# Kernel tuning notes

Measured on AMD Instinct MI355X. Metric: run time of the kernel, lower is better.

The kernel has to match this reference:

```python
"""Hybrid bidirectional encoder block (one layer) applied to two request groups that share the same weights.

Block (sandwich-normalised, adaLN-conditioned, two sub-layers):
  token-mixing sub-layer: u = RMSNorm(h)*(1+scale1)+shift1 ; one combined input projection u @ w_in whose
    columns are split into [q | k | v | B | C | x_in | gate_attn | gate_conv];
    branch A: GQA (32 q heads, 8 kv heads, head_dim 128) with per-head RMS-normalised q/k and 2-D axial rotary
      (first 64 rotary dims <- row t // GRID_W, last 64 <- column t % GRID_W), bidirectional, swept in 128-query blocks;
    branch B: short gated conv y = B * dwconv3(C * x_in) (centred width-3 depthwise conv);
    merge: sigmoid(gate_attn) * A + sigmoid(gate_conv) * B  (both D_MODEL wide), then one output projection w_o;
    h += gate1 * RMSNorm_post(out)
  channel sub-layer: u2 = RMSNorm(h)*(1+scale2)+shift2 ; z = dwconv3(u2 @ w_up) ; SwiGLU ; @ w_down ;
    h += gate2 * RMSNorm_post(.)
  (shift, scale, gate) x 2 come from silu(c) @ w_ada + b_ada per sequence.

Inputs:  x_prompt (BATCH, SEQ, D_MODEL), x_sample (DEC_BATCH, DEC_SEQ, D_MODEL),
         c_prompt (BATCH, D_MODEL), c_sample (DEC_BATCH, D_MODEL), weights stacked over DEPTH.
Outputs: (y_prompt (BATCH, SEQ, D_MODEL), y_sample (DEC_BATCH, DEC_SEQ, D_MODEL)).
"""
import jax, jax.numpy as jnp
from jax import lax
import numpy as np

D_MODEL = 4096
BATCH = 8
SEQ = 2048
DEPTH = 1
DEC_BATCH = 1
DEC_SEQ = 8192

HEAD_DIM = 128
N_HEADS = D_MODEL // HEAD_DIM
N_KV_HEADS = N_HEADS // 4
GQA_GROUP = N_HEADS // N_KV_HEADS
Q_DIM = N_HEADS * HEAD_DIM
KV_DIM = N_KV_HEADS * HEAD_DIM
CONV_DIM = D_MODEL
CONV_WIDTH = 3
D_FF = 11008
GRID_W = 64
Q_BLOCK = 128
ROPE_THETA = 10000.0
AXIAL_DIM = HEAD_DIM // 2
NORM_EPS = 1e-6
IN_SIZES = [Q_DIM, KV_DIM, KV_DIM, CONV_DIM, CONV_DIM, CONV_DIM, D_MODEL, D_MODEL]
IN_COLS = int(sum(IN_SIZES))
IN_SPLITS = [int(v) for v in np.cumsum(IN_SIZES)[:-1]]


def rmsnorm(x, g):
    xf = x.astype(jnp.float32)
    y = xf * lax.rsqrt(jnp.mean(xf * xf, axis=-1, keepdims=True) + NORM_EPS)
    return (y * g.astype(jnp.float32)).astype(x.dtype)


def dwconv3(x, w, b):
    xp = jnp.pad(x, ((0, 0), (1, 1), (0, 0)))
    return xp[:, :-2] * w[0] + xp[:, 1:-1] * w[1] + xp[:, 2:] * w[2] + b


def axial_angles(seq_len, dtype):
    n_rows = seq_len // GRID_W
    rows = jnp.repeat(jnp.arange(n_rows, dtype=jnp.int32), GRID_W)
    cols = jnp.arange(seq_len, dtype=jnp.int32) - rows * GRID_W
    inv_freq = ROPE_THETA ** (-jnp.arange(0, AXIAL_DIM, 2, dtype=jnp.float32) / AXIAL_DIM)
    ang_r = rows.astype(jnp.float32)[:, None] * inv_freq[None, :]
    ang_c = cols.astype(jnp.float32)[:, None] * inv_freq[None, :]
    f = lambda a: (jnp.cos(a)[:, None, :].astype(dtype), jnp.sin(a)[:, None, :].astype(dtype))
    return f(ang_r), f(ang_c)


def rope_half(x, cos, sin):
    h = x.shape[-1] // 2
    x1, x2 = x[..., :h], x[..., h:]
    return jnp.concatenate([x1 * cos - x2 * sin, x2 * cos + x1 * sin], axis=-1)


def axial_rope(x, rc, cc):
    return jnp.concatenate([rope_half(x[..., :AXIAL_DIM], *rc), rope_half(x[..., AXIAL_DIM:], *cc)], axis=-1)


def block_attention(q, k, v):
    b, s = q.shape[0], q.shape[1]
    nb = s // Q_BLOCK
    qb = q.reshape(b, nb, Q_BLOCK, N_KV_HEADS, GQA_GROUP, HEAD_DIM).transpose(1, 0, 2, 3, 4, 5)
    scale = HEAD_DIM ** -0.5

    def one_block(q_blk):
        sc = jnp.einsum('bqkgd,bskd->bkgqs', q_blk, k).astype(jnp.float32) * scale
        p = jax.nn.softmax(sc, axis=-1).astype(v.dtype)
        return jnp.einsum('bkgqs,bskd->bqkgd', p, v)

    out = lax.map(one_block, qb)
    return out.transpose(1, 0, 2, 3, 4, 5).reshape(b, s, Q_DIM)


def encoder_layer(h, c, w_ada, b_ada, g_mix_pre, w_in, g_q, g_k, conv_w, conv_b, w_o, g_mix_post,
                  g_ffn_pre, w_up, ffn_conv_w, ffn_conv_b, w_down, g_ffn_post):
    b, s, _ = h.shape
    mod = jnp.einsum('bd,de->be', jax.nn.silu(c), w_ada) + b_ada
    sh1, sc1, gt1, sh2, sc2, gt2 = jnp.split(mod[:, None, :], 6, axis=-1)

    u = rmsnorm(h, g_mix_pre) * (1 + sc1) + sh1
    proj = jnp.einsum('bsd,de->bse', u, w_in)
    q, k, v, gb, gc, xin, ga_attn, ga_conv = jnp.split(proj, IN_SPLITS, axis=-1)
    q = rmsnorm(q.reshape(b, s, N_HEADS, HEAD_DIM), g_q)
    k = rmsnorm(k.reshape(b, s, N_KV_HEADS, HEAD_DIM), g_k)
    v = v.reshape(b, s, N_KV_HEADS, HEAD_DIM)
    rc, cc = axial_angles(s, h.dtype)
    q = axial_rope(q, rc, cc)
    k = axial_rope(k, rc, cc)
    attn = block_attention(q, k, v)
    conv = gb * dwconv3(gc * xin, conv_w, conv_b)
    merged = jax.nn.sigmoid(ga_attn) * attn + jax.nn.sigmoid(ga_conv) * conv
    out = jnp.einsum('bsd,de->bse', merged, w_o)
    h = h + gt1 * rmsnorm(out, g_mix_post)

    u2 = rmsnorm(h, g_ffn_pre) * (1 + sc2) + sh2
    z = dwconv3(jnp.einsum('bsd,df->bsf', u2, w_up), ffn_conv_w, ffn_conv_b)
    za, zb = jnp.split(z, 2, axis=-1)
    y = jnp.einsum('bsf,fd->bsd', jax.nn.silu(za) * zb, w_down)
    h = h + gt2 * rmsnorm(y, g_ffn_post)
    return h


def setup_inputs(seed: int = 0) -> dict:
    key = jax.random.key(seed)
    ks = jax.random.split(key, 20)
    nrm = lambda k, shape, s: jax.random.normal(k, shape, jnp.float32) * s
    gain = lambda k, shape: 1.0 + 0.05 * jax.random.normal(k, shape, jnp.float32)
    return {
        'x_prompt': nrm(ks[0], (BATCH, SEQ, D_MODEL), 1.0),
        'x_sample': nrm(ks[1], (DEC_BATCH, DEC_SEQ, D_MODEL), 1.0),
        'c_prompt': nrm(ks[2], (BATCH, D_MODEL), 1.0),
        'c_sample': nrm(ks[3], (DEC_BATCH, D_MODEL), 1.0),
        'w_ada': nrm(ks[4], (DEPTH, D_MODEL, 6 * D_MODEL), D_MODEL ** -0.5),
        'b_ada': nrm(ks[5], (DEPTH, 6 * D_MODEL), 0.02),
        'g_mix_pre': gain(ks[6], (DEPTH, D_MODEL)),
        'w_in': nrm(ks[7], (DEPTH, D_MODEL, IN_COLS), D_MODEL ** -0.5),
        'g_q': gain(ks[8], (DEPTH, HEAD_DIM)),
        'g_k': gain(ks[9], (DEPTH, HEAD_DIM)),
        'conv_w': nrm(ks[10], (DEPTH, CONV_WIDTH, CONV_DIM), CONV_WIDTH ** -0.5),
        'conv_b': nrm(ks[11], (DEPTH, CONV_DIM), 0.02),
        'w_o': nrm(ks[12], (DEPTH, D_MODEL, D_MODEL), D_MODEL ** -0.5),
        'g_mix_post': gain(ks[13], (DEPTH, D_MODEL)),
        'g_ffn_pre': gain(ks[14], (DEPTH, D_MODEL)),
        'w_up': nrm(ks[15], (DEPTH, D_MODEL, 2 * D_FF), D_MODEL ** -0.5),
        'ffn_conv_w': nrm(ks[16], (DEPTH, CONV_WIDTH, 2 * D_FF), CONV_WIDTH ** -0.5),
        'ffn_conv_b': nrm(ks[17], (DEPTH, 2 * D_FF), 0.02),
        'w_down': nrm(ks[18], (DEPTH, D_FF, D_MODEL), D_FF ** -0.5),
        'g_ffn_post': gain(ks[19], (DEPTH, D_MODEL)),
    }


def reference(x_prompt, x_sample, c_prompt, c_sample, w_ada, b_ada, g_mix_pre, w_in, g_q, g_k,
              conv_w, conv_b, w_o, g_mix_post, g_ffn_pre, w_up, ffn_conv_w, ffn_conv_b, w_down,
              g_ffn_post):
    hp = x_prompt
    hs = x_sample
    for l in range(DEPTH):
        p = (w_ada[l], b_ada[l], g_mix_pre[l], w_in[l], g_q[l], g_k[l], conv_w[l], conv_b[l], w_o[l],
             g_mix_post[l], g_ffn_pre[l], w_up[l], ffn_conv_w[l], ffn_conv_b[l], w_down[l], g_ffn_post[l])
        hp = encoder_layer(hp, c_prompt, *p)
        hs = encoder_layer(hs, c_sample, *p)
    y_prompt = hp
    y_sample = hs
    return (y_prompt, y_sample)
```

## Files before the change

### kernel.hip

```cpp
#include <hip/hip_runtime.h>
#include <cstdio>
#include <cstdint>
#include <type_traits>

#ifndef MK_PER_PHASE
#define MK_PER_PHASE 0
#endif

#define GAS __attribute__((address_space(1)))
#define LAS __attribute__((address_space(3)))
typedef unsigned short bf16;
typedef short bf16x8 __attribute__((ext_vector_type(8)));
typedef short s16x4 __attribute__((ext_vector_type(4)));
typedef float f32x4 __attribute__((ext_vector_type(4)));
typedef float f32x16 __attribute__((ext_vector_type(16)));
typedef unsigned u32x4 __attribute__((ext_vector_type(4)));
typedef unsigned u32x2 __attribute__((ext_vector_type(2)));
typedef int i32x4 __attribute__((ext_vector_type(4)));

constexpr int DM = 4096, MP = 16384, MS = 8192, MROWS = MP + MS;
constexpr int SEQP = 2048, SEQS = 8192, NSEQ = 9;
constexpr int NIN = 26624, NUP = 22016, DFF = 11008, KVD = 1024;
constexpr int NINA = 8192, NINB = 18432;
#ifndef UP_T8
// ... 583 lines not shown
        sum = 0u; cnt = 0u; mine = 0u;
#pragma unroll
        for (unsigned j = 0; j < 16; ++j) { const unsigned c = xb_ld(&bar[XB_XCNT(j)]); sum += c; cnt += (c > 0u) ? 1u : 0u; mine = (j == x) ? c : mine; }
        if (sum == G) break;
        __builtin_amdgcn_s_sleep(1);
        if ((++sp & 255u) == 0u) { if (xb_ld(&bar[XB_TMO])) break; if (sp > XB_SPIN_CAP) { atomicAdd(&bar[XB_TMO], 1u); break; } }
    }
    nloc = mine > 0u ? mine : 1u; nx = cnt > 0u ? cnt : 1u;
}
__device__ __forceinline__ void xcd_barrier(const XcdBarrier& b) {
    asm volatile("s_waitcnt vmcnt(0)" ::: "memory");
    __syncthreads();
    if (threadIdx.x == 0) {
        unsigned* bar = b.bar;
        __builtin_amdgcn_s_waitcnt(0);
        unsigned nloc = b.st[0], nx = b.st[1];
        if (nloc == 0u) { xcd_barrier_complete(bar, b.x, nloc, nx); b.st[0] = nloc; b.st[1] = nx; }
        const unsigned old = xb_add(&bar[XB_XSUB(b.x)], 1u);
        const unsigned gen = old / nloc;
        if (old + 1u == (gen + 1u) * nloc) {
            __builtin_amdgcn_fence(__ATOMIC_RELEASE, "agent");
            asm volatile("s_waitcnt vmcnt(0)" ::: "memory");
            const unsigned og = xb_add(&bar[XB_TOP], 1u);
            const unsigned tg = og / nx;
            if (og + 1u == (tg + 1u) * nx) xb_add(&bar[XB_TOPGEN], 1u);
            else XB_SPIN(xb_ld(&bar[XB_TOPGEN]) == tg, bar);
            __builtin_amdgcn_fence(__ATOMIC_ACQUIRE, "agent");
            xb_add(&bar[XB_XGEN(b.x)], 1u);
            asm volatile("s_waitcnt vmcnt(0)" ::: "memory");
        } else {
            XB_SPIN(xb_ld(&bar[XB_XGEN(b.x)]) == gen, bar);
            __builtin_amdgcn_fence(__ATOMIC_ACQUIRE, "agent");
            asm volatile("s_waitcnt vmcnt(0)" ::: "memory");
        }
    }
    __syncthreads();
}

struct Args {
    const float *xp, *xs, *cp, *cs, *w_ada, *b_ada, *g_mix_pre, *w_in, *g_q, *g_k, *conv_w, *conv_b, *w_o, *g_mix_post, *g_ffn_pre, *w_up, *ffn_conv_w, *ffn_conv_b, *w_down, *g_ffn_post;
    float* out; unsigned char* ws; int ph_lo, ph_hi;
};
struct Frame { LAS unsigned char* lds; int tid, lane, wave, vcu, G; };
typedef const Args __attribute__((address_space(4)))* ArgsP;
__device__ __forceinline__ ArgsP kargs() { ArgsP p = (ArgsP)__builtin_amdgcn_kernarg_segment_ptr(); asm volatile("" : "+s"(p)); return p; }
__device__ __forceinline__ Frame make_frame(LAS unsigned char* lds) { Frame F; F.lds = lds; int t = threadIdx.x; asm volatile("" : "+v"(t)); F.tid = t; F.lane = t & 63; F.wave = __builtin_amdgcn_readfirstlane(t >> 6);
    F.G = gridDim.x; { const int bx = blockIdx.x; F.vcu = (F.G % 8 == 0) ? (bx % 8) * (F.G / 8) + bx / 8 : bx; } return F; }

__device__ __forceinline__ float wave_sum(float v) {
#pragma unroll
    for (int o = 1; o < 64; o <<= 1) v += __shfl_xor(v, o);
    return v;
}
__device__ __forceinline__ int seq_of(int m) { return m < MP ? (m >> 11) : 8; }
__device__ __forceinline__ int pos_of(int m) { return m < MP ? (m & (SEQP - 1)) : (m - MP); }
__device__ __forceinline__ const float* xrow(const float* xp, const float* xs, int m) { return m < MP ? xp + (size_t)m * DM : xs + (size_t)(m - MP) * DM; }

__device__ __forceinline__ int inA_logical(int np) {
    const int pn = np >> 8, c = np & 255;
    return (c < 128 ? 10240 : 14336) + 128 * pn + (c & 127);
}
__device__ __forceinline__ int inB_logical(int np) {
    if (np < 6144) return np;
    if (np < 10240) return np + 12288;
    const int pn = (np - 10240) >> 8, c = np & 255;
    return (c < 128 ? 6144 : 22528) + 128 * pn + (c & 127);
}
__device__ __forceinline__ int up_logical(int np) { const int pn = np >> 8, c = np & 255; return (c < 128 ? 0 : DFF) + 128 * pn + (c & 127); }

__device__ __forceinline__ int qk_perm6(int d) { return (d & 3) | (((d >> 5) & 1) << 2) | (((d >> 2) & 3) << 3) | (((d >> 4) & 1) << 5); }
template <bool QKP> __device__ __forceinline__ void transpose_item(const float* W, int K, int N, bf16* WT, int k0, int nlog0, int nphys0, LAS float* scr, int lane) {
    const float* src = W + (size_t)k0 * N + nlog0 + lane;
#pragma unroll 16
    for (int i = 0; i < 64; ++i) scr[i * 65 + lane] = src[(size_t)i * N];
    LDS_WAIT(); asm volatile("" ::: "memory");
    const int c = lane & 7, n8 = lane >> 3;
#pragma unroll
    for (int j = 0; j < 8; ++j) { const int n = n8 + 8 * j; const LAS float* s = scr + (8 * c) * 65 + n;
        u32x4 o; o.x = pk2(s[0], s[65]); o.y = pk2(s[2 * 65], s[3 * 65]); o.z = pk2(s[4 * 65], s[5 * 65]); o.w = pk2(s[6 * 65], s[7 * 65]);
        *(GAS u32x4*)(WT + (size_t)(nphys0 + (QKP ? qk_perm6(n) : n)) * K + k0 + 8 * c) = o; }
    LDS_WAIT(); asm volatile("" ::: "memory");
}

__device__ __forceinline__ void amax_item(bool QKP, const float* W, int N, int k0, int nlog0, int nphys0, unsigned* camax, int lane) {
    const float* src = W + (size_t)k0 * N + nlog0 + lane; float m = 0.f;
#pragma unroll 8
    for (int i = 0; i < 64; ++i) m = fmaxf(m, fabsf(src[(size_t)i * N]));
    (void)__hip_atomic_fetch_max(camax + nphys0 + (QKP ? qk_perm6(lane) : lane), __float_as_uint(m), __ATOMIC_RELAXED, __HIP_MEMORY_SCOPE_AGENT);
}
template <bool SAT> __device__ __forceinline__ unsigned pack_q8s(float a, float b, float c, float d, float s) {
    const float M = 12582912.0f; float ya, yb, yc, yd;
    if (SAT) { ya = __builtin_amdgcn_fmed3f(a * s, -127.f, 127.f) + M; yb = __builtin_amdgcn_fmed3f(b * s, -127.f, 127.f) + M; yc = __builtin_amdgcn_fmed3f(c * s, -127.f, 127.f) + M; yd = __builtin_amdgcn_fmed3f(d * s, -127.f, 127.f) + M; }
    else { ya = fmaf(a, s, M); yb = fmaf(b, s, M); yc = fmaf(c, s, M); yd = fmaf(d, s, M); }
    return __builtin_amdgcn_perm(__float_as_uint(yb), __float_as_uint(ya), 0x0c0c0400u) | __builtin_amdgcn_perm(__float_as_uint(yd), __float_as_uint(yc), 0x04000c0cu);
}
__device__ __forceinline__ unsigned pack_q8(float a, float b, float c, float d) { return pack_q8s<true>(a, b, c, d, 1.0f); }
__device__ __forceinline__ void transpose_item_i8(bool QKP, const float* W, int K, int N, signed char* W8, int k0, int nlog0, int nphys0, const unsigned* camax, float* swp, LAS float* scr, int lane) {
    const float* src = W + (size_t)k0 * N + nlog0 + lane;
#pragma unroll 16
    for (int i = 0; i < 64; ++i) scr[i * 65 + lane] = src[(size_t)i * N];
    LDS_WAIT(); asm volatile("" ::: "memory");
    const int c = lane & 3, n16 = lane >> 2;
#pragma unroll
    for (int j = 0; j < 4; ++j) { const int n = n16 + 16 * j, np = nphys0 + (QKP ? qk_perm6(n) : n); const LAS float* sp = scr + (16 * c) * 65 + n;
        const float amax = __uint_as_float(camax[np]), inv = amax > 0.f ? 127.0f / amax : 0.f;
        u32x4 o; o.x = pack_q8(sp[0] * inv, sp[65] * inv, sp[2 * 65] * inv, sp[3 * 65] * inv); o.y = pack_q8(sp[4 * 65] * inv, sp[5 * 65] * inv, sp[6 * 65] * inv, sp[7 * 65] * inv);
        o.z = pack_q8(sp[8 * 65] * inv, sp[9 * 65] * inv, sp[10 * 65] * inv, sp[11 * 65] * inv); o.w = pack_q8(sp[12 * 65] * inv, sp[13 * 65] * inv, sp[14 * 65] * inv, sp[15 * 65] * inv);
        *(GAS u32x4*)(W8 + (size_t)np * K + k0 + 16 * c) = o;
        if (k0 == 0 && c == 0) swp[np] = amax * (1.0f / 127.0f); }
    LDS_WAIT(); asm volatile("" ::: "memory");
}

__device__ __forceinline__ void fwht64(float (&v)[64]) {
#pragma unroll
    for (int st = 1; st < 64; st <<= 1)
#pragma unroll
        for (int i = 0; i < 64; ++i) if (!(i & st)) { const float a = v[i], b = v[i + st]; v[i] = a + b; v[i + st] = a - b; }
}
__device__ __forceinline__ f32x4 fwht64_row(f32x4 x, int lane) {
    { const float a = x[0] + x[1], b = x[0] - x[1], c = x[2] + x[3], d = x[2] - x[3]; x[0] = a + c; x[1] = b + d; x[2] = a - c; x[3] = b - d; }
#define FW_DPP(v, ctrl) __int_as_float(__builtin_amdgcn_update_dpp(0, __float_as_int(v), (ctrl), 0xf, 0xf, true))
#pragma unroll
    for (int e = 0; e < 4; ++e) { float own = x[e], pr;
        pr = FW_DPP(own, 0xB1); own = (lane & 1) ? pr - own : own + pr;
        pr = FW_DPP(own, 0x4E); own = (lane & 2) ? pr - own : own + pr;
        { const float up = FW_DPP(own, 0x104), dn = FW_DPP(own, 0x114); own = (lane & 4) ? dn - own : own + up; }
        { const float up = FW_DPP(own, 0x108), dn = FW_DPP(own, 0x118); own = (lane & 8) ? dn - own : own + up; }
        x[e] = own; }
#undef FW_DPP
    return x;
}
__device__ __forceinline__ void amax_item_h(bool QKP, const float* W, int N, int k0, int nlog0, int nphys0, unsigned* camax, int lane) {
    const float* src = W + (size_t)k0 * N + nlog0 + lane; float v[64];
#pragma unroll
    for (int i = 0; i < 64; ++i) v[i] = src[(size_t)i * N];
    fwht64(v); float m = 0.f;
#pragma unroll
    for (int i = 0; i < 64; ++i) m = fmaxf(m, fabsf(v[i]));
    (void)__hip_atomic_fetch_max(camax + nphys0 + (QKP ? qk_perm6(lane) : lane), __float_as_uint(m), __ATOMIC_RELAXED, __HIP_MEMORY_SCOPE_AGENT);
}
__device__ __forceinline__ void transpose_item_i8_h(bool QKP, const float* W, int K, int N, signed char* W8, int k0, int nlog0, int nphys0, const unsigned* camax, float* swp, int lane) {
    const float* src = W + (size_t)k0 * N + nlog0 + lane; float v[64];
#pragma unroll
    for (int i = 0; i < 64; ++i) v[i] = src[(size_t)i * N];
    fwht64(v);
    const int np = nphys0 + (QKP ? qk_perm6(lane) : lane); const float amax = AMX_SAFETY * __uint_as_float(camax[np]), inv = amax > 0.f ? 127.0f / amax : 0.f;
    GAS u32x4* dst = (GAS u32x4*)(W8 + (size_t)np * K + k0);
#pragma unroll
    for (int q = 0; q < 4; ++q) { u32x4 o; o.x = pack_q8s<true>(v[16 * q], v[16 * q + 1], v[16 * q + 2], v[16 * q + 3], inv); o.y = pack_q8s<true>(v[16 * q + 4], v[16 * q + 5], v[16 * q + 6], v[16 * q + 7], inv);
        o.z = pack_q8s<true>(v[16 * q + 8], v[16 * q + 9], v[16 * q + 10], v[16 * q + 11], inv); o.w = pack_q8s<true>(v[16 * q + 12], v[16 * q + 13], v[16 * q + 14], v[16 * q + 15], inv); dst[q] = o; }
    if (k0 == 0) swp[np] = amax * (1.0f / (127.0f * 64.0f));
}

__device__ __forceinline__ void sincos_d(double a, double& s, double& c) {
    const double TWO_PI_HI = 6.283185307179586, TWO_PI_LO = 2.4492935982947064e-16;
    const double k = __builtin_rint(a * 0.15915494309189535);
    double r = __builtin_fma(-k, TWO_PI_HI, a); r = __builtin_fma(-k, TWO_PI_LO, r);
    const double q = r * 0.25, z = q * q;
    double sp = -1.0 / 1307674368000.0; sp = sp * z + 1.0 / 6227020800.0; sp = sp * z - 1.0 / 39916800.0; sp = sp * z + 1.0 / 362880.0; sp = sp * z - 1.0 / 5040.0; sp = sp * z + 1.0 / 120.0; sp = sp * z - 1.0 / 6.0; sp = sp * z + 1.0;
    double cp = 1.0 / 20922789888000.0; cp = cp * z - 1.0 / 87178291200.0; cp = cp * z + 1.0 / 479001600.0; cp = cp * z - 1.0 / 3628800.0; cp = cp * z + 1.0 / 40320.0; cp = cp * z - 1.0 / 720.0; cp = cp * z + 1.0 / 24.0; cp = cp * z - 0.5; cp = cp * z + 1.0;
    double s1 = q * sp, c1 = cp;
    double s2 = 2.0 * s1 * c1, c2 = 1.0 - 2.0 * s1 * s1;
    s = 2.0 * s2 * c2; c = 1.0 - 2.0 * s2 * s2;
}

__device__ __forceinline__ void phase0(LAS unsigned char* lds_) {
    const ArgsP ap = kargs(); Frame F = make_frame(lds_);
    unsigned char* ws = ap->ws;
    { const int idx = blockIdx.x * 512 + F.tid;
      if (idx < 4096) { const int pos = idx >> 5, f = idx & 31; double inv = 1.0; for (int i = 0; i < f; ++i) inv *= 0.7498942093324558;
          double s, c; sincos_d((double)pos * inv, s, c); float* rope = (float*)(ws + WS_ROPE); rope[idx] = (float)c; rope[4096 + idx] = (float)s; } }
    float* mod = (float*)(ws + WS_MOD);
    {
        LAS float* sc = (LAS float*)(F.lds + F.wave * 6144);
        LAS float* RED = (LAS float*)(F.lds + 49152);
        const int sub = F.lane / 24, c4 = F.lane - 24 * sub; const bool actv = F.lane < 48; const int kw0 = F.wave * 512;
        for (int cb = blockIdx.x; cb < (6 * DM) / 96; cb += F.G) {
            const int n0 = cb * 96;
            f32x4 acc[9];
#pragma unroll
            for (int sq = 0; sq < 9; ++sq) acc[sq] = (f32x4){0.f, 0.f, 0.f, 0.f};
            for (int kc = 0; kc < 512; kc += 128) {
                for (int idx = F.lane; idx < 128 * 9; idx += 64) { const int k = idx / 9, sq = idx - 9 * k; const float c = sq < 8 ? ap->cp[sq * DM + kw0 + kc + k] : ap->cs[kw0 + kc + k]; sc[k * 12 + sq] = c / (1.0f + __expf(-c)); }
                LDS_WAIT(); asm volatile("" ::: "memory");
                if (actv) { const float* wp = ap->w_ada + (size_t)(kw0 + kc + sub) * (6 * DM) + n0 + 4 * c4;
#pragma unroll 8
                    for (int it = 0; it < 64; ++it) {
                        const f32x4 w = *(const f32x4*)(wp + (size_t)it * (2 * 6 * DM)); const LAS float* sr = sc + (2 * it + sub) * 12;
                        const f32x4 s0 = *(const LAS f32x4*)sr, s1 = *(const LAS f32x4*)(sr + 4), s2 = *(const LAS f32x4*)(sr + 8);
                        acc[0] += s0[0] * w; acc[1] += s0[1] * w; acc[2] += s0[2] * w; acc[3] += s0[3] * w;
                        acc[4] += s1[0] * w; acc[5] += s1[1] * w; acc[6] += s1[2] * w; acc[7] += s1[3] * w; acc[8] += s2[0] * w; } }
                LDS_WAIT(); asm volatile("" ::: "memory");
            }
            if (actv) {
#pragma unroll
                for (int sq = 0; sq < 9; ++sq) *(LAS f32x4*)(RED + ((F.wave * 2 + sub) * 9 + sq) * 96 + 4 * c4) = acc[sq]; }
            __syncthreads();
            for (int t = F.tid; t < 9 * 96; t += 512) { const int sq = t / 96, c = t - 96 * sq; float sum = ap->b_ada[n0 + c];
#pragma unroll
                for (int p = 0; p < 16; ++p) sum += RED[(p * 9 + sq) * 96 + c];
                mod[(size_t)sq * (6 * DM) + n0 + c] = sum; }
            __syncthreads();
        }
    }
    __syncthreads();
    LAS float* scr = (LAS float*)(F.lds + F.wave * TR_SCR);
    const int gw = F.vcu * 8 + F.wave, NGW = F.G * 8;
    constexpr int I_INA = 64 * (NINA / 64), I_AMX = 64 * (NINB / 64), I_O = 64 * 64;
    unsigned* camax = (unsigned*)(ws + WS_CAMAX);
    for (int it = gw; it < I_INA; it += NGW) { const int nb = NINA / 64, kb = it / nb, nbk = it - kb * nb; transpose_item<false>(ap->w_in, DM, NIN, (bf16*)(ws + WS_WIN), kb * 64, inA_logical(nbk * 64), nbk * 64, scr, F.lane); }
    if (T8 < NT_UP) for (int it = (gw + 1536) % NGW; it < 64 * (NT_UP - T8) * 4; it += NGW) { const int nb = (NT_UP - T8) * 4, kb = it / nb, np0 = T8 * 256 + (it - kb * nb) * 64; transpose_item<false>(ap->w_up, DM, NUP, (bf16*)(ws + WS_WUP), kb * 64, up_logical(np0), np0, scr, F.lane); }
    if (T8 > 0) { unsigned* camax2 = (unsigned*)(ws + WS_CAMAX2);
        for (int it = (gw + 1536) % NGW; it < (64 / AMX_STRIDE) * T8 * 4; it += NGW) { const int nb = T8 * 4, kb = (it / nb) * AMX_STRIDE, np0 = (it - (it / nb) * nb) * 64; if (UP_ROT) amax_item_h(false, ap->w_up, NUP, kb * 64, up_logical(np0), np0, camax2, F.lane); else amax_item(false, ap->w_up, NUP, kb * 64, up_logical(np0), np0, camax2, F.lane); } }
    for (int it = gw; it < I_O; it += NGW) { const int kb = it >> 6, nbk = it & 63; transpose_item<false>(ap->w_o, DM, DM, (bf16*)(ws + WS_WO), kb * 64, nbk * 64, nbk * 64, scr, F.lane); }
    { unsigned* camax3 = (unsigned*)(ws + WS_CAMAX3);
        for (int it = (gw + 512) % NGW; it < ((DFF / 64 + AMX_STRIDE - 1) / AMX_STRIDE) * 64; it += NGW) { const int kb = (it >> 6) * AMX_STRIDE, nbk = it & 63; amax_item_h(false, ap->w_down, DM, kb * 64, nbk * 64, nbk * 64, camax3, F.lane); } }
    for (int it = gw; it < I_AMX / AMX_STRIDE; it += NGW) { const int nb = NINB / 64, kb = (it / nb) * AMX_STRIDE, nbk = it - (it / nb) * nb;
        amax_item_h(nbk < 80, ap->w_in, NIN, kb * 64, inB_logical(nbk * 64), nbk * 64, camax, F.lane); }
}

__device__ __forceinline__ void tail_copy_wdown(LAS unsigned char* lds_, int nwg) {
    const ArgsP ap = kargs(); Frame F = make_frame(lds_);
    const int G = F.G, extra = nwg % G, bx = blockIdx.x;
    if (extra == 0 || bx < extra) return;
    const int nb = G - extra, gw = (bx - extra) * 8 + F.wave, NGW = nb * 8;
    LAS float* scr = (LAS float*)(F.lds + F.wave * TR_SCR);
    for (int it = gw; it < (DFF / 64) * 64; it += NGW) { const int kb = it >> 6, nbk = it & 63; transpose_item_i8_h(false, ap->w_down, DFF, DM, (signed char*)(ap->ws + WS_WDN), kb * 64, nbk * 64, nbk * 64, (const unsigned*)(ap->ws + WS_CAMAX3), (float*)(ap->ws + WS_SWD), F.lane); }
}

__device__ __forceinline__ void v8t_pass(LAS unsigned char* lds_) {
    const ArgsP ap = kargs(); Frame F = make_frame(lds_);
    const bf16* V = (const bf16*)(ap->ws + WS_V); unsigned char* V8T = ap->ws + WS_V8T;
    LAS unsigned char* T = F.lds + F.wave * TR_SCR;
    const int gw = F.vcu * 8 + F.wave, NGW = F.G * 8;
    for (int it = gw; it < 8 * (MROWS / 64); it += NGW) {
        const int kvh = it & 7, tile = it >> 3;
        const bf16* src = V + (size_t)tile * 64 * KVD + kvh * 128 + (F.lane & 15) * 8;
#pragma unroll 4
        for (int ps = 0; ps < 16; ++ps) {
            const int kap = 4 * ps + (F.lane >> 4);
            const u32x4 w = *(const u32x4*)(src + (size_t)kap * KVD);
            const int pos = 32 * ((kap >> 2) & 1) + 16 * (kap >> 5) + (kap & 3) + 4 * ((kap & 31) >> 3);
            const int lo = att::cvt4_fp8(att::bflo(w.x), att::bfhi(w.x), att::bflo(w.y), att::bfhi(w.y)), hi4 = att::cvt4_fp8(att::bflo(w.z), att::bfhi(w.z), att::bflo(w.w), att::bfhi(w.w));
            LAS unsigned char* t = T + ((F.lane & 15) * 8) * 80 + pos;
            t[0] = (unsigned char)lo; t[80] = (unsigned char)(lo >> 8); t[160] = (unsigned char)(lo >> 16); t[240] = (unsigned char)(lo >> 24);
            t[320] = (unsigned char)hi4; t[400] = (unsigned char)(hi4 >> 8); t[480] = (unsigned char)(hi4 >> 16); t[560] = (unsigned char)(hi4 >> 24);
        }
        LDS_WAIT(); asm volatile("" ::: "memory");
        unsigned char* dst = V8T + (size_t)(kvh * (MROWS / 64) + tile) * 8192;
#pragma unroll
        for (int q = 0; q < 8; ++q) { const int id = q * 64 + F.lane; *(u32x4*)(dst + id * 16) = *(const LAS u32x4*)(T + (id >> 2) * 80 + (id & 3) * 16); }
        LDS_WAIT(); asm volatile("" ::: "memory");
    }
}

__device__ __forceinline__ void phase_rows_u(LAS unsigned char* lds_) {
    const ArgsP ap = kargs(); Frame F = make_frame(lds_);
    const int gw = F.vcu * 8 + F.wave, NGW = F.G * 8; const float* mod = (const float*)(ap->ws + WS_MOD); bf16* U = (bf16*)(ap->ws + WS_U);
    unsigned char* U8 = (unsigned char*)ap->out + OUT_U8; float* SU = (float*)(ap->ws + WS_SU);
    {
        LAS float* scr = (LAS float*)(F.lds + F.wave * TR_SCR); const unsigned* camax = (const unsigned*)(ap->ws + WS_CAMAX); float* swp = (float*)(ap->ws + WS_SWP); signed char* W8 = (signed char*)(ap->ws + WS_W8);
        for (int it = gw; it < 64 * (NINB / 64); it += NGW) { const int nb = NINB / 64, kb = it / nb, nbk = it - kb * nb;
            transpose_item_i8_h(nbk < 80, ap->w_in, DM, NIN, W8, kb * 64, inB_logical(nbk * 64), nbk * 64, camax, swp, F.lane); }        if (T8 > 0) { const unsigned* camax2 = (const unsigned*)(ap->ws + WS_CAMAX2); float* swpu = (float*)(ap->ws + WS_SWPU); signed char* W8U = (signed char*)(ap->ws + WS_WUP);
            for (int it = (gw + 1024) % NGW; it < 64 * T8 * 4; it += NGW) { const int nb = T8 * 4, kb = it / nb, np0 = (it - kb * nb) * 64; if (UP_ROT) transpose_item_i8_h(false, ap->w_up, DM, NUP, W8U, kb * 64, up_logical(np0), np0, camax2, swpu, F.lane); else transpose_item_i8(false, ap->w_up, DM, NUP, W8U, kb * 64, up_logical(np0), np0, camax2, swpu, scr, F.lane); } }
    }
    for (int m = gw; m < MROWS; m += NGW) {
        const f32x4* xr = (const f32x4*)xrow(ap->xp, ap->xs, m) + F.lane; const float* md = mod + (size_t)seq_of(m) * (6 * DM);
        f32x4 v[16]; float s = 0.f;
#pragma unroll
        for (int j = 0; j < 16; ++j) { v[j] = xr[64 * j]; s += (v[j][0] * v[j][0] + v[j][1] * v[j][1]) + (v[j][2] * v[j][2] + v[j][3] * v[j][3]); }
        const float rstd = 1.0f / sqrtf(wave_sum(s) * (1.0f / DM) + NORM_EPS); float am = 0.f;
#pragma unroll
        for (int j = 0; j < 16; ++j) { const int ch = 4 * (F.lane + 64 * j);
            const f32x4 g = *(const f32x4*)(ap->g_mix_pre + ch), sh = *(const f32x4*)(md + ch), scl = *(const f32x4*)(md + DM + ch);
            const f32x4 u = (v[j] * rstd) * g * (1.0f + scl) + sh;
            u32x2 w; w.x = pk2(u[0], u[1]); w.y = pk2(u[2], u[3]); *(u32x2*)(U + (size_t)m * DM + ch) = w;
            const f32x4 r = fwht64_row(u, F.lane); v[j] = r;
            am = fmaxf(fmaxf(am, fmaxf(fabsf(r[0]), fabsf(r[1]))), fmaxf(fabsf(r[2]), fabsf(r[3]))); }
#pragma unroll
        for (int o = 1; o < 64; o <<= 1) am = fmaxf(am, __shfl_xor(am, o));
        const float inv = am > 0.f ? 127.0f / am : 0.f;
        if (F.lane == 0) SU[m] = am * (1.0f / 127.0f);
#pragma unroll
        for (int j = 0; j < 16; ++j) *(unsigned*)(U8 + (size_t)m * DM + 4 * (F.lane + 64 * j)) = pack_q8s<false>(v[j][0], v[j][1], v[j][2], v[j][3], inv);
    }
}

__device__ __forceinline__ void hadamard_frags(bf16x8 (&HA)[8], int lane) {
    const int fr = lane & 15, fq = lane >> 4;
#pragma unroll
    for (int mi = 0; mi < 4; ++mi)
#pragma unroll
        for (int ks = 0; ks < 2; ++ks) { bf16x8 a;
#pragma unroll
            for (int i = 0; i < 8; ++i) a[i] = (short)((__builtin_popcount((16 * mi + fr) & (32 * ks + 8 * fq + i)) & 1) ? 0xBF80 : 0x3F80);
            HA[2 * mi + ks] = a; }
}
__device__ __forceinline__ void hadamard_rows_mfma(f32x4 (&C)[16], const bf16x8 (&HA)[8], LAS unsigned char* buf, int lane) {
    const int fr = lane & 15, fq = lane >> 4;
    bf16x8 B[8];
#pragma unroll
    for (int nj = 0; nj < 4; ++nj)
#pragma unroll
        for (int ks = 0; ks < 2; ++ks) B[2 * nj + ks] = *(const LAS bf16x8*)(buf + (16 * nj + fr) * 144 + (32 * ks + 8 * fq) * 2);
#pragma unroll
    for (int mi = 0; mi < 4; ++mi)
#pragma unroll
        for (int nj = 0; nj < 4; ++nj) { f32x4 c = {0.f, 0.f, 0.f, 0.f};
            c = __builtin_amdgcn_mfma_f32_16x16x32_bf16(HA[2 * mi], B[2 * nj], c, 0, 0, 0); c = __builtin_amdgcn_mfma_f32_16x16x32_bf16(HA[2 * mi + 1], B[2 * nj + 1], c, 0, 0, 0);
            C[4 * mi + nj] = c; }
}
__device__ __forceinline__ void hadamard_rows_mfma_l(f32x4 (&C)[16], const LAS unsigned char* hl, LAS unsigned char* buf, int lane) {
    const int fr = lane & 15, fq = lane >> 4;
    bf16x8 B[8];
#pragma unroll
    for (int nj = 0; nj < 4; ++nj)
#pragma unroll
        for (int ks = 0; ks < 2; ++ks) B[2 * nj + ks] = *(const LAS bf16x8*)(buf + (16 * nj + fr) * 144 + (32 * ks + 8 * fq) * 2);
#pragma unroll
    for (int mi = 0; mi < 4; ++mi) { const bf16x8 a0 = *(const LAS bf16x8*)(hl + ((2 * mi) * 64 + lane) * 16), a1 = *(const LAS bf16x8*)(hl + ((2 * mi + 1) * 64 + lane) * 16);
#pragma unroll
        for (int nj = 0; nj < 4; ++nj) { f32x4 c = {0.f, 0.f, 0.f, 0.f};
            c = __builtin_amdgcn_mfma_f32_16x16x32_bf16(a0, B[2 * nj], c, 0, 0, 0); c = __builtin_amdgcn_mfma_f32_16x16x32_bf16(a1, B[2 * nj + 1], c, 0, 0, 0);
            C[4 * mi + nj] = c; } }
}
__device__ __forceinline__ void phase_rows_mid(LAS unsigned char* lds_) {
    const ArgsP ap = kargs(); Frame F = make_frame(lds_);
    const float* mod = (const float*)(ap->ws + WS_MOD); bf16* U = (bf16*)(ap->ws + WS_U); const bf16* OUT = (const bf16*)(ap->ws + WS_OUT);
    unsigned char* U28 = ap->ws + WS_U28; float* SU2 = (float*)(ap->ws + WS_SU2);
    LAS f32x4* VL = (LAS f32x4*)F.lds;
    LAS unsigned char* hb = F.lds + 49152 + F.wave * 9216;
    LAS unsigned char* hl = F.lds + 122880;
    if (F.wave == 0) { bf16x8 HA[8]; hadamard_frags(HA, F.lane);
#pragma unroll
        for (int f = 0; f < 8; ++f) *(LAS bf16x8*)(hl + (f * 64 + F.lane) * 16) = HA[f]; }
    const int NSTEP = (MROWS / 8 + F.G - 1) / F.G;
    int cur = -1;
    f32x4 xv[16]; u32x2 ow[16];
    { const int mf = F.vcu * NSTEP * 8 + F.wave; if (mf < MROWS) { const f32x4* xr0 = (const f32x4*)xrow(ap->xp, ap->xs, mf) + F.lane;
#pragma unroll
        for (int j = 0; j < 16; ++j) { ow[j] = *(const u32x2*)(OUT + (size_t)mf * DM + 4 * (F.lane + 64 * j)); xv[j] = xr0[64 * j]; } } }
    for (int i = 0; i < NSTEP; ++i) {
        const int m0 = (F.vcu * NSTEP + i) * 8; if (m0 >= MROWS) break;
        const int m = m0 + F.wave, sq = seq_of(m0), mnx = (i + 1 < NSTEP && m0 + 8 < MROWS) ? m + 8 : m;
        if (sq != cur) {
            __syncthreads();
            const f32x4* md4 = (const f32x4*)(mod + (size_t)sq * (6 * DM)); const f32x4* gpo = (const f32x4*)ap->g_mix_post; const f32x4* gfp = (const f32x4*)ap->g_ffn_pre;
            for (int c = F.tid; c < 1024; c += 512) { VL[c] = md4[2 * 1024 + c] * gpo[c]; VL[1024 + c] = gfp[c] * (1.0f + md4[4 * 1024 + c]); VL[2048 + c] = md4[3 * 1024 + c]; }
            __syncthreads(); cur = sq;
        }
        f32x4 h[16]; float s = 0.f;
#pragma unroll
        for (int j = 0; j < 16; ++j) { const u32x2 w = ow[j]; h[j] = (f32x4){bflo(w.x), bfhi(w.x), bflo(w.y), bfhi(w.y)};
            s += (h[j][0] * h[j][0] + h[j][1] * h[j][1]) + (h[j][2] * h[j][2] + h[j][3] * h[j][3]); }
#pragma unroll
        for (int j = 0; j < 16; ++j) ow[j] = *(const u32x2*)(OUT + (size_t)mnx * DM + 4 * (F.lane + 64 * j));
        const float rstd1 = 1.0f / sqrtf(wave_sum(s) * (1.0f / DM) + NORM_EPS);
        float s2 = 0.f;
#pragma unroll
        for (int j = 0; j < 16; ++j) { const int c = F.lane + 64 * j;
            h[j] = xv[j] + VL[c] * (h[j] * rstd1);
            { u32x2 hw; hw.x = pk2(h[j][0], h[j][1]); hw.y = pk2(h[j][2], h[j][3]); *(u32x2*)(U + (size_t)m * DM + 4 * c) = hw; }
            s2 += (h[j][0] * h[j][0] + h[j][1] * h[j][1]) + (h[j][2] * h[j][2] + h[j][3] * h[j][3]); }
        { const f32x4* xrn = (const f32x4*)xrow(ap->xp, ap->xs, mnx) + F.lane;
#pragma unroll
          for (int j = 0; j < 16; ++j) xv[j] = xrn[64 * j]; }
        const float rstd2 = 1.0f / sqrtf(wave_sum(s2) * (1.0f / DM) + NORM_EPS); float am = 0.f;
#pragma unroll
        for (int j = 0; j < 16; ++j) { const int c = F.lane + 64 * j;
            const f32x4 u = (h[j] * rstd2) * VL[1024 + c] + VL[2048 + c];
            u32x2 w; w.x = pk2(u[0], u[1]); w.y = pk2(u[2], u[3]);
            *(LAS u32x2*)(hb + (4 * j + (F.lane >> 4)) * 144 + (F.lane & 15) * 8) = w; }
        LDS_WAIT();
        f32x4 C[16]; hadamard_rows_mfma_l(C, hl, hb, F.lane);
#pragma unroll
        for (int t = 0; t < 16; ++t) am = fmaxf(fmaxf(am, fmaxf(fabsf(C[t][0]), fabsf(C[t][1]))), fmaxf(fabsf(C[t][2]), fabsf(C[t][3])));
#pragma unroll
        for (int o = 1; o < 64; o <<= 1) am = fmaxf(am, __shfl_xor(am, o));
        const float inv = am > 0.f ? 127.0f / am : 0.f;
        if (F.lane == 0) SU2[m] = am * (1.0f / 127.0f);
        LDS_WAIT();
#pragma unroll
        for (int mi = 0; mi < 4; ++mi)
#pragma unroll
            for (int nj = 0; nj < 4; ++nj) { const f32x4 c = C[4 * mi + nj];
                *(LAS unsigned*)(hb + (16 * nj + (F.lane & 15)) * 64 + 16 * mi + 4 * (F.lane >> 4)) = pack_q8s<false>(c[0], c[1], c[2], c[3], inv); }
        LDS_WAIT();
#pragma unroll
        for (int q = 0; q < 4; ++q) *(u32x4*)(U28 + (size_t)m * DM + q * 1024 + F.lane * 16) = *(const LAS u32x4*)(hb + q * 1024 + F.lane * 16);
        LDS_WAIT();
    }
    __syncthreads();
}

__device__ __forceinline__ void phase_fixup(LAS unsigned char* lds_) {
    const ArgsP ap = kargs(); Frame F = make_frame(lds_);
    const int gw = F.vcu * 8 + F.wave, NGW = F.G * 8; const float* SB = (const float*)(ap->ws + WS_SB); bf16* ACT = (bf16*)(ap->ws + WS_ACT);
    constexpr int NCB = 22, NSTRIP = MROWS / 128;
    for (int it = gw; it < NSTRIP * 2 * NCB; it += NGW) {
        const int cb = it % NCB, sl = it / NCB, strip = sl >> 1, last = sl & 1, f0 = cb * 512 + F.lane * 8;
        if (f0 >= DFF) continue;
        const int row = strip * 128 + (last ? 127 : 0), seqlen = row < MP ? SEQP : SEQS, t = row < MP ? (row & (SEQP - 1)) : (row - MP);
        const bool has_nb = last ? (t != seqlen - 1) : (t != 0);
        const int pc = 256 * (f0 >> 7) + (f0 & 127);
        const float* part = SB + ((size_t)strip * 4 + (last ? 3 : 2)) * NUP + pc;
        const float* nb = SB + ((size_t)(last ? strip + 1 : strip - 1) * 4 + (last ? 0 : 1)) * NUP + pc;
        const float* wrow = ap->ffn_conv_w + (last ? 2 * NUP : 0);
        float ov[8];
#pragma unroll
        for (int h = 0; h < 2; ++h) {
            const f32x4 pa = *(const f32x4*)(part + 4 * h), pb = *(const f32x4*)(part + 128 + 4 * h);
            f32x4 na = (f32x4){0.f, 0.f, 0.f, 0.f}, nbv = na;
            if (has_nb) { na = *(const f32x4*)(nb + 4 * h); nbv = *(const f32x4*)(nb + 128 + 4 * h); }
            const f32x4 wa = *(const f32x4*)(wrow + f0 + 4 * h), wb = *(const f32x4*)(wrow + DFF + f0 + 4 * h);
            const f32x4 za = pa + wa * na, zb = pb + wb * nbv;
#pragma unroll
            for (int e = 0; e < 4; ++e) ov[4 * h + e] = za[e] * __builtin_amdgcn_rcpf(1.0f + __builtin_amdgcn_exp2f(-1.4426950408889634f * za[e])) * zb[e];
        }
        u32x4 w; w.x = pk2(ov[0], ov[1]); w.y = pk2(ov[2], ov[3]); w.z = pk2(ov[4], ov[5]); w.w = pk2(ov[6], ov[7]);
        *(u32x4*)(ACT + (size_t)row * DFF + f0) = w;
    }
}

__device__ __forceinline__ void phase_actq(LAS unsigned char* lds_) {
    const ArgsP ap = kargs(); Frame F = make_frame(lds_);
    const int gw = F.vcu * 8 + F.wave, NGW = F.G * 8; const bf16* ACT = (const bf16*)(ap->ws + WS_ACT); unsigned char* A8 = ap->ws + WS_ACT8; float* SA = (float*)(ap->ws + WS_SA);
    constexpr int NBLK = DFF / 64;
    bf16x8 HA[8]; hadamard_frags(HA, F.lane);
    LAS unsigned char* hb = F.lds + F.wave * 4096;
    const int fr = F.lane & 15, fq = F.lane >> 4;
    bf16x8 BB[24];
#define AQ_LOADB(ROW, CH) do { _Pragma("unroll") for (int nj = 0; nj < 4; ++nj) { int blk = 64 * (CH) + 16 * nj + fr; blk = blk < NBLK ? blk : NBLK - 1; \
        _Pragma("unroll") for (int ks = 0; ks < 2; ++ks) BB[8 * (CH) + 2 * nj + ks] = *(const bf16x8*)((ROW) + blk * 64 + 32 * ks + 8 * fq); } } while (0)
#define AQ_MMA(CH) do { _Pragma("unroll") for (int mi = 0; mi < 4; ++mi) _Pragma("unroll") for (int nj = 0; nj < 4; ++nj) { f32x4 c = {0.f, 0.f, 0.f, 0.f}; \
        c = __builtin_amdgcn_mfma_f32_16x16x32_bf16(HA[2 * mi], BB[8 * (CH) + 2 * nj], c, 0, 0, 0); c = __builtin_amdgcn_mfma_f32_16x16x32_bf16(HA[2 * mi + 1], BB[8 * (CH) + 2 * nj + 1], c, 0, 0, 0); C[4 * mi + nj] = c; } } while (0)
    if (gw < MROWS) { const bf16* row0 = ACT + (size_t)gw * DFF; AQ_LOADB(row0, 0); AQ_LOADB(row0, 1); AQ_LOADB(row0, 2); }
    for (int m = gw; m < MROWS; m += NGW) {
        const bf16* rown = ACT + (size_t)((m + NGW < MROWS) ? m + NGW : m) * DFF;
        float am = 0.f;
#pragma unroll
        for (int ch = 0; ch < 3; ++ch) { f32x4 C[16]; AQ_MMA(ch);
#pragma unroll
            for (int t = 0; t < 16; ++t) am = fmaxf(fmaxf(am, fmaxf(fabsf(C[t][0]), fabsf(C[t][1]))), fmaxf(fabsf(C[t][2]), fabsf(C[t][3]))); }
#pragma unroll
        for (int o = 1; o < 64; o <<= 1) am = fmaxf(am, __shfl_xor(am, o));
        const float inv = am > 0.f ? 127.0f / am : 0.f;
        if (F.lane == 0) SA[m] = am * (1.0f / 127.0f);
#pragma unroll
        for (int ch = 0; ch < 3; ++ch) { f32x4 C[16]; AQ_MMA(ch);
#pragma unroll
            for (int mi = 0; mi < 4; ++mi)
#pragma unroll
                for (int nj = 0; nj < 4; ++nj) { const f32x4 c = C[4 * mi + nj];
                    *(LAS unsigned*)(hb + (16 * nj + fr) * 64 + 16 * mi + 4 * fq) = pack_q8s<false>(c[0], c[1], c[2], c[3], inv); }
            AQ_LOADB(rown, ch);
            LDS_WAIT();
            const int nbytes = (ch < 2 ? 64 : NBLK - 128) * 64;
#pragma unroll
            for (int q = 0; q < 4; ++q) { const int off = q * 1024 + F.lane * 16; if (off < nbytes) *(u32x4*)(A8 + (size_t)m * DFF + ch * 4096 + off) = *(const LAS u32x4*)(hb + off); }
            LDS_WAIT();
        }
    }
#undef AQ_LOADB
#undef AQ_MMA
}

__device__ __forceinline__ void phase_rows_final(LAS unsigned char* lds_) {
    const ArgsP ap = kargs(); Frame F = make_frame(lds_);
    const float* mod = (const float*)(ap->ws + WS_MOD); const bf16* Y = (const bf16*)(ap->ws + WS_Y); const bf16* H1 = (const bf16*)(ap->ws + WS_U);
    LAS f32x4* VL = (LAS f32x4*)F.lds;
    const int NSTEP = (MROWS / 8 + F.G - 1) / F.G;
    int cur = -1;
    u32x2 yw[16], hw[16];
    { const int mf = F.vcu * NSTEP * 8 + F.wave; if (mf < MROWS) {
#pragma unroll
        for (int j = 0; j < 16; ++j) { yw[j] = *(const u32x2*)(Y + (size_t)mf * DM + 4 * (F.lane + 64 * j)); hw[j] = *(const u32x2*)(H1 + (size_t)mf * DM + 4 * (F.lane + 64 * j)); } } }
    for (int i = 0; i < NSTEP; ++i) {
        const int m0 = (F.vcu * NSTEP + i) * 8; if (m0 >= MROWS) break;
        const int m = m0 + F.wave, sq = seq_of(m0), mnx = (i + 1 < NSTEP && m0 + 8 < MROWS) ? m + 8 : m;
        if (sq != cur) {
            __syncthreads();
            const f32x4* md4 = (const f32x4*)(mod + (size_t)sq * (6 * DM)); const f32x4* gpo = (const f32x4*)ap->g_ffn_post;
            for (int c = F.tid; c < 1024; c += 512) VL[c] = md4[5 * 1024 + c] * gpo[c];
            __syncthreads(); cur = sq;
        }
        f32x4 h[16], r[16]; float s = 0.f;
#pragma unroll
        for (int j = 0; j < 16; ++j) { const u32x2 w = yw[j]; h[j] = (f32x4){bflo(w.x), bfhi(w.x), bflo(w.y), bfhi(w.y)}; const u32x2 q = hw[j]; r[j] = (f32x4){bflo(q.x), bfhi(q.x), bflo(q.y), bfhi(q.y)};
            s += (h[j][0] * h[j][0] + h[j][1] * h[j][1]) + (h[j][2] * h[j][2] + h[j][3] * h[j][3]); }
#pragma unroll
        for (int j = 0; j < 16; ++j) { yw[j] = *(const u32x2*)(Y + (size_t)mnx * DM + 4 * (F.lane + 64 * j)); hw[j] = *(const u32x2*)(H1 + (size_t)mnx * DM + 4 * (F.lane + 64 * j)); }
        const float rstd = 1.0f / sqrtf(wave_sum(s) * (1.0f / DM) + NORM_EPS);
#pragma unroll
        for (int j = 0; j < 16; ++j) { const int c = F.lane + 64 * j; *(f32x4*)(ap->out + (size_t)m * DM + 4 * c) = r[j] + VL[c] * (h[j] * rstd); }
    }
    __syncthreads();
}

constexpr int NPHASE = 12;
__global__ void __launch_bounds__(512, 2) fwd_kernel(Args args) {
    extern __shared__ __attribute__((aligned(16))) unsigned char lds[];
    LAS unsigned char* L = (LAS unsigned char*)lds;
    volatile LAS unsigned* MISC = (volatile LAS unsigned*)(L + LDSCTL_OFF);
    for (int u = threadIdx.x; u < (LDS_BYTES - LDSCTL_OFF) / 4; u += 512) ((LAS unsigned*)(L + LDSCTL_OFF))[u] = 0u;
    __syncthreads();
    XcdBarrier bar; bar.bar = (unsigned*)(args.ws + WS_CTL) + CW_BAR; bar.x = 0; bar.st = nullptr;
#if !MK_PER_PHASE
    bar = xcd_barrier_post((unsigned*)(args.ws + WS_CTL) + CW_BAR, MISC + 8);
#endif
#ifndef PH_MASK
#define PH_MASK 0xffff
#endif
#if MK_PER_PHASE
    const int lo = args.ph_lo, hi = args.ph_hi;
#define IN(k) (((PH_MASK >> (k)) & 1) && lo <= (k) && (k) < hi)
#define SEAM(k) do { } while (0)
#else
#define IN(k) ((PH_MASK >> (k)) & 1)
#define SEAM(k) xcd_barrier(bar)
#endif
    if (IN(0)) { phase0(L); } SEAM(0);
    if (IN(1)) { phase_rows_u(L); } SEAM(1);
    if (IN(2)) {
        const ArgsP ap = kargs(); unsigned char* ws = ap->ws; const int G = gridDim.x; unsigned char* ob = (unsigned char*)ap->out;
        pg8::Gemm g{(const bf16*)(ob + OUT_U8), (const bf16*)(ws + WS_W8), MROWS, NINB, DM / 2}; pg8::StaticOrder S; S.init(MROWS, NINB, G, (int)blockIdx.x);
        pg8::EpiInB E{ws, ap->g_q, ap->g_k, (LAS float*)(L + XS_OFF)};
        pg8::gemm_phase<pg8::EpiInB, pg8::StaticOrder, PG8_ALIGN, PG8_SP2, PG8_BAL>(L, g, S, E);
// ... 84 lines not shown
```

Baseline: 8.229 ms.

## Transpose weights in 128-row K chunks and revert mid-phase prefetch and LDS Hadamard

The weight transpose-and-quantise items now process two 64-row K blocks per item, halving the item count and writing 32 contiguous bytes per column. This is meant to cut loop overhead and improve write coalescing, at the cost of more registers per lane. In the mid-row phase, the Hadamard fragments go back to registers instead of LDS, and the next-row OUT prefetch is removed so OUT is loaded directly each step. That lowers register pressure but gives up load/compute overlap.

```diff
diff --git a/kernel.hip b/kernel.hip
--- a/kernel.hip
+++ b/kernel.hip
@@ -759,6 +759,24 @@
     if (k0 == 0) swp[np] = amax * (1.0f / (127.0f * 64.0f));
 }
 
+__device__ __forceinline__ void transpose_item_i8_h2(bool QKP, const float* W, int K, int N, signed char* W8, int k0, int nlog0, int nphys0, const unsigned* camax, float* swp, int lane) {
+    const float* src = W + (size_t)k0 * N + nlog0 + lane; float va[64], vb[64];
+#pragma unroll
+    for (int i = 0; i < 64; ++i) va[i] = src[(size_t)i * N];
+#pragma unroll
+    for (int i = 0; i < 64; ++i) vb[i] = src[(size_t)(64 + i) * N];
+    fwht64(va); fwht64(vb);
+    const int np = nphys0 + (QKP ? qk_perm6(lane) : lane); const float amax = AMX_SAFETY * __uint_as_float(camax[np]), inv = amax > 0.f ? 127.0f / amax : 0.f;
+    GAS u32x4* dst = (GAS u32x4*)(W8 + (size_t)np * K + k0);
+#pragma unroll
+    for (int q = 0; q < 4; ++q) { u32x4 o; o.x = pack_q8s<true>(va[16 * q], va[16 * q + 1], va[16 * q + 2], va[16 * q + 3], inv); o.y = pack_q8s<true>(va[16 * q + 4], va[16 * q + 5], va[16 * q + 6], va[16 * q + 7], inv);
+        o.z = pack_q8s<true>(va[16 * q + 8], va[16 * q + 9], va[16 * q + 10], va[16 * q + 11], inv); o.w = pack_q8s<true>(va[16 * q + 12], va[16 * q + 13], va[16 * q + 14], va[16 * q + 15], inv); dst[q] = o; }
+#pragma unroll
+    for (int q = 0; q < 4; ++q) { u32x4 o; o.x = pack_q8s<true>(vb[16 * q], vb[16 * q + 1], vb[16 * q + 2], vb[16 * q + 3], inv); o.y = pack_q8s<true>(vb[16 * q + 4], vb[16 * q + 5], vb[16 * q + 6], vb[16 * q + 7], inv);
+        o.z = pack_q8s<true>(vb[16 * q + 8], vb[16 * q + 9], vb[16 * q + 10], vb[16 * q + 11], inv); o.w = pack_q8s<true>(vb[16 * q + 12], vb[16 * q + 13], vb[16 * q + 14], vb[16 * q + 15], inv); dst[4 + q] = o; }
+    if (k0 == 0) swp[np] = amax * (1.0f / (127.0f * 64.0f));
+}
+
 __device__ __forceinline__ void sincos_d(double a, double& s, double& c) {
     const double TWO_PI_HI = 6.283185307179586, TWO_PI_LO = 2.4492935982947064e-16;
     const double k = __builtin_rint(a * 0.15915494309189535);
@@ -867,9 +885,9 @@
     unsigned char* U8 = (unsigned char*)ap->out + OUT_U8; float* SU = (float*)(ap->ws + WS_SU);
     {
         LAS float* scr = (LAS float*)(F.lds + F.wave * TR_SCR); const unsigned* camax = (const unsigned*)(ap->ws + WS_CAMAX); float* swp = (float*)(ap->ws + WS_SWP); signed char* W8 = (signed char*)(ap->ws + WS_W8);
-        for (int it = gw; it < 64 * (NINB / 64); it += NGW) { const int nb = NINB / 64, kb = it / nb, nbk = it - kb * nb;
-            transpose_item_i8_h(nbk < 80, ap->w_in, DM, NIN, W8, kb * 64, inB_logical(nbk * 64), nbk * 64, camax, swp, F.lane); }        if (T8 > 0) { const unsigned* camax2 = (const unsigned*)(ap->ws + WS_CAMAX2); float* swpu = (float*)(ap->ws + WS_SWPU); signed char* W8U = (signed char*)(ap->ws + WS_WUP);
-            for (int it = (gw + 1024) % NGW; it < 64 * T8 * 4; it += NGW) { const int nb = T8 * 4, kb = it / nb, np0 = (it - kb * nb) * 64; if (UP_ROT) transpose_item_i8_h(false, ap->w_up, DM, NUP, W8U, kb * 64, up_logical(np0), np0, camax2, swpu, F.lane); else transpose_item_i8(false, ap->w_up, DM, NUP, W8U, kb * 64, up_logical(np0), np0, camax2, swpu, scr, F.lane); } }
+        for (int it = gw; it < 32 * (NINB / 64); it += NGW) { const int nb = NINB / 64, kb = it / nb, nbk = it - kb * nb;
+            transpose_item_i8_h2(nbk < 80, ap->w_in, DM, NIN, W8, kb * 128, inB_logical(nbk * 64), nbk * 64, camax, swp, F.lane); }        if (T8 > 0) { const unsigned* camax2 = (const unsigned*)(ap->ws + WS_CAMAX2); float* swpu = (float*)(ap->ws + WS_SWPU); signed char* W8U = (signed char*)(ap->ws + WS_WUP);
+            for (int it = (gw + 1024) % NGW; it < (UP_ROT ? 32 : 64) * T8 * 4; it += NGW) { const int nb = T8 * 4, kb = it / nb, np0 = (it - kb * nb) * 64; if (UP_ROT) transpose_item_i8_h2(false, ap->w_up, DM, NUP, W8U, kb * 128, up_logical(np0), np0, camax2, swpu, F.lane); else transpose_item_i8(false, ap->w_up, DM, NUP, W8U, kb * 64, up_logical(np0), np0, camax2, swpu, scr, F.lane); } }
     }
     for (int m = gw; m < MROWS; m += NGW) {
         const f32x4* xr = (const f32x4*)xrow(ap->xp, ap->xs, m) + F.lane; const float* md = mod + (size_t)seq_of(m) * (6 * DM);
@@ -917,36 +935,19 @@
             c = __builtin_amdgcn_mfma_f32_16x16x32_bf16(HA[2 * mi], B[2 * nj], c, 0, 0, 0); c = __builtin_amdgcn_mfma_f32_16x16x32_bf16(HA[2 * mi + 1], B[2 * nj + 1], c, 0, 0, 0);
             C[4 * mi + nj] = c; }
 }
-__device__ __forceinline__ void hadamard_rows_mfma_l(f32x4 (&C)[16], const LAS unsigned char* hl, LAS unsigned char* buf, int lane) {
-    const int fr = lane & 15, fq = lane >> 4;
-    bf16x8 B[8];
-#pragma unroll
-    for (int nj = 0; nj < 4; ++nj)
-#pragma unroll
-        for (int ks = 0; ks < 2; ++ks) B[2 * nj + ks] = *(const LAS bf16x8*)(buf + (16 * nj + fr) * 144 + (32 * ks + 8 * fq) * 2);
-#pragma unroll
-    for (int mi = 0; mi < 4; ++mi) { const bf16x8 a0 = *(const LAS bf16x8*)(hl + ((2 * mi) * 64 + lane) * 16), a1 = *(const LAS bf16x8*)(hl + ((2 * mi + 1) * 64 + lane) * 16);
-#pragma unroll
-        for (int nj = 0; nj < 4; ++nj) { f32x4 c = {0.f, 0.f, 0.f, 0.f};
-            c = __builtin_amdgcn_mfma_f32_16x16x32_bf16(a0, B[2 * nj], c, 0, 0, 0); c = __builtin_amdgcn_mfma_f32_16x16x32_bf16(a1, B[2 * nj + 1], c, 0, 0, 0);
-            C[4 * mi + nj] = c; } }
-}
 __device__ __forceinline__ void phase_rows_mid(LAS unsigned char* lds_) {
     const ArgsP ap = kargs(); Frame F = make_frame(lds_);
     const float* mod = (const float*)(ap->ws + WS_MOD); bf16* U = (bf16*)(ap->ws + WS_U); const bf16* OUT = (const bf16*)(ap->ws + WS_OUT);
     unsigned char* U28 = ap->ws + WS_U28; float* SU2 = (float*)(ap->ws + WS_SU2);
     LAS f32x4* VL = (LAS f32x4*)F.lds;
     LAS unsigned char* hb = F.lds + 49152 + F.wave * 9216;
-    LAS unsigned char* hl = F.lds + 122880;
-    if (F.wave == 0) { bf16x8 HA[8]; hadamard_frags(HA, F.lane);
-#pragma unroll
-        for (int f = 0; f < 8; ++f) *(LAS bf16x8*)(hl + (f * 64 + F.lane) * 16) = HA[f]; }
+    bf16x8 HA[8]; hadamard_frags(HA, F.lane);
     const int NSTEP = (MROWS / 8 + F.G - 1) / F.G;
     int cur = -1;
-    f32x4 xv[16]; u32x2 ow[16];
+    f32x4 xv[16];
     { const int mf = F.vcu * NSTEP * 8 + F.wave; if (mf < MROWS) { const f32x4* xr0 = (const f32x4*)xrow(ap->xp, ap->xs, mf) + F.lane;
 #pragma unroll
-        for (int j = 0; j < 16; ++j) { ow[j] = *(const u32x2*)(OUT + (size_t)mf * DM + 4 * (F.lane + 64 * j)); xv[j] = xr0[64 * j]; } } }
+        for (int j = 0; j < 16; ++j) xv[j] = xr0[64 * j]; } }
     for (int i = 0; i < NSTEP; ++i) {
         const int m0 = (F.vcu * NSTEP + i) * 8; if (m0 >= MROWS) break;
         const int m = m0 + F.wave, sq = seq_of(m0), mnx = (i + 1 < NSTEP && m0 + 8 < MROWS) ? m + 8 : m;
@@ -958,10 +959,8 @@
         }
         f32x4 h[16]; float s = 0.f;
 #pragma unroll
-        for (int j = 0; j < 16; ++j) { const u32x2 w = ow[j]; h[j] = (f32x4){bflo(w.x), bfhi(w.x), bflo(w.y), bfhi(w.y)};
+        for (int j = 0; j < 16; ++j) { const u32x2 w = *(const u32x2*)(OUT + (size_t)m * DM + 4 * (F.lane + 64 * j)); h[j] = (f32x4){bflo(w.x), bfhi(w.x), bflo(w.y), bfhi(w.y)};
             s += (h[j][0] * h[j][0] + h[j][1] * h[j][1]) + (h[j][2] * h[j][2] + h[j][3] * h[j][3]); }
-#pragma unroll
-        for (int j = 0; j < 16; ++j) ow[j] = *(const u32x2*)(OUT + (size_t)mnx * DM + 4 * (F.lane + 64 * j));
         const float rstd1 = 1.0f / sqrtf(wave_sum(s) * (1.0f / DM) + NORM_EPS);
         float s2 = 0.f;
 #pragma unroll
@@ -979,7 +978,7 @@
             u32x2 w; w.x = pk2(u[0], u[1]); w.y = pk2(u[2], u[3]);
             *(LAS u32x2*)(hb + (4 * j + (F.lane >> 4)) * 144 + (F.lane & 15) * 8) = w; }
         LDS_WAIT();
-        f32x4 C[16]; hadamard_rows_mfma_l(C, hl, hb, F.lane);
+        f32x4 C[16]; hadamard_rows_mfma(C, HA, hb, F.lane);
 #pragma unroll
         for (int t = 0; t < 16; ++t) am = fmaxf(fmaxf(am, fmaxf(fabsf(C[t][0]), fabsf(C[t][1]))), fmaxf(fabsf(C[t][2]), fabsf(C[t][3])));
 #pragma unroll
```

Measured after the change: 8.208 ms. About the same (-0.3%).
